# Performance work log

Measured on AMD Instinct MI355X. Metric: run time of the kernel, lower is better.

## Reference

```python
"""Hybrid decoder trunk: DEPTH layers of parallel head groups (dilated sliding-window attention + HGRN2 gated linear recurrence), memory cross-attention and squared-ReLU MLP.

Inputs:  x (BATCH, SEQ, D_MODEL), mem (BATCH, N_MEM, D_MODEL), per-layer parameters stacked on a leading DEPTH axis.
Output:  (BATCH, SEQ, D_MODEL).
"""
import math
import jax, jax.numpy as jnp
from jax import lax
import numpy as np

D_MODEL = 1024
BATCH = 32
SEQ = 2048
DEPTH = 2

N_MEM = 256
EPS = 1e-6
NEG = -1e30
F_MIN = 1e-12
ATT_HEADS = 8
ATT_HEAD_DIM = 64
ATT_W = ATT_HEADS * ATT_HEAD_DIM
DILATED_PATTERNS = ((128, 1), (512, 4), (2048, 16))
BLK = 128
HG_HEADS = 4
HG_HEAD_DIM = 128
HG_W = HG_HEADS * HG_HEAD_DIM
HG_CHUNK = 32
MIX_W = ATT_W + HG_W
IN_W = 3 * ATT_W + 4 * HG_W
MEM_HEADS = 4
MEM_HEAD_DIM = D_MODEL // MEM_HEADS
D_FF = 4 * D_MODEL


def rms_norm(x, g):
    xf = x.astype(jnp.float32)
    y = xf * lax.rsqrt(jnp.mean(xf * xf, axis=-1, keepdims=True) + EPS)
    return (y * g.astype(jnp.float32)).astype(x.dtype)


def dilated_branch(q, k, v, window, dilation, slopes):
    """Causal dilated sliding window. q,k,v: (B,S,H,E) float32.
    Query t attends to t, t-d, t-2d, ... down to t-window. Keys are gathered by stride:
    positions with equal residue mod d form a subsequence on which the pattern is a
    banded window of window//d steps, swept in blocks of BLK queries (current + previous block of keys).
    Returns normalised output (B,S,H,E) and log-sum-exp (B,S,H)."""
    B_, S_, H_, E_ = q.shape
    steps = window // dilation
    L = S_ // dilation
    nb = -(-L // BLK)
    Lp = nb * BLK

    def split(t):
        t = t.reshape(B_, L, dilation, H_, E_).transpose(0, 2, 3, 1, 4)
        t = jnp.pad(t, ((0, 0), (0, 0), (0, 0), (0, Lp - L), (0, 0)))
        return t.reshape(B_, dilation, H_, nb, BLK, E_)

    def with_prev(t):
        prev = jnp.pad(t, ((0, 0), (0, 0), (0, 0), (1, 0), (0, 0), (0, 0)))[:, :, :, :-1]
        return jnp.concatenate([prev, t], axis=-2)

    qb = split(q)
    kx = with_prev(split(k))
    vx = with_prev(split(v))
    s = jnp.einsum('bdhnqe,bdhnke->bdhnqk', qb, kx) * (1.0 / math.sqrt(E_))
    qi = jnp.arange(BLK)[:, None]
    kj = jnp.arange(2 * BLK)[None, :]
    step = qi + BLK - kj
    blk = jnp.arange(nb)[:, None, None]
    valid = (step >= 0) & (step <= steps) & (blk * BLK + kj - BLK >= 0)
    bias = -slopes[:, None, None, None] * (step * dilation).astype(jnp.float32)[None, None]
    s = jnp.where(valid, s + bias, NEG)
    lse = jax.nn.logsumexp(s, axis=-1)
    p = jnp.where(valid, jnp.exp(s - lse[..., None]), 0.0)
    o = jnp.einsum('bdhnqk,bdhnke->bdhnqe', p, vx)
    o = o.reshape(B_, dilation, H_, Lp, E_)[:, :, :, :L].transpose(0, 3, 1, 2, 4).reshape(B_, S_, H_, E_)
    lse = lse.reshape(B_, dilation, H_, Lp)[..., :L].transpose(0, 3, 1, 2).reshape(B_, S_, H_)
    return o, lse


def hgrn2_recurrence(q, f_logit, i, lb):
    """HGRN2: f = lb + (1-lb) sigmoid(f_logit); S_t = diag(f_t) S_{t-1} + (1-f_t) i_t^T; o_t = S_t^T q_t.
    q, f_logit, i: (B,S,H,K); lb: (H,K). Chunkwise: exact intra-chunk pairwise decays, scan over chunks."""
    B_, S_, H_, K_ = q.shape
    q = jax.nn.silu(q.astype(jnp.float32))
    i = i.astype(jnp.float32)
    fl = f_logit.astype(jnp.float32)
    f = lb + (1.0 - lb) * jax.nn.sigmoid(fl)
    log_f = jnp.log(jnp.maximum(f, F_MIN))
    k = (1.0 - lb) * jax.nn.sigmoid(-fl)
    n = S_ // HG_CHUNK

    def chunks(t):
        return t.reshape(B_, n, HG_CHUNK, H_, K_).transpose(1, 0, 3, 2, 4)

    qc, kc, vc, gc = chunks(q), chunks(k), chunks(i), chunks(log_f)
    bc = jnp.cumsum(gc, axis=-2)
    causal = jnp.tril(jnp.ones((HG_CHUNK, HG_CHUNK), dtype=bool))[:, :, None]

    def step(state, inp):
        qt, kt, vt, bt = inp
        diff = bt[..., :, None, :] - bt[..., None, :, :]
        decay = jnp.where(causal, jnp.exp(jnp.where(causal, diff, 0.0)), 0.0)
        scores = jnp.einsum('bhtk,bhsk,bhtsk->bhts', qt, kt, decay)
        o = jnp.einsum('bhts,bhsv->bhtv', scores, vt) + jnp.einsum('bhtk,bhkv->bhtv', qt * jnp.exp(bt), state)
        b_last = bt[..., -1:, :]
        state = jnp.exp(b_last[..., 0, :])[..., None] * state + jnp.einsum('bhsk,bhsv->bhkv', kt * jnp.exp(b_last - bt), vt)
        return state, o

    state0 = jnp.zeros((B_, H_, K_, K_), jnp.float32)
    _, o = lax.scan(step, state0, (qc, kc, vc, bc))
    return o.transpose(1, 0, 3, 2, 4).reshape(B_, S_, H_, K_)


def setup_inputs(seed: int = 0) -> dict:
    key = jax.random.key(seed)
    ks = jax.random.split(key, 20)
    f32 = jnp.float32

    def w(k, shape, fan_in):
        return jax.random.normal(k, shape, f32) * fan_in ** -0.5

    def gain(k, shape):
        return 1.0 + 0.02 * jax.random.normal(k, shape, f32)

    return {
        "x": jax.random.normal(ks[0], (BATCH, SEQ, D_MODEL), f32),
        "mem": jax.random.normal(ks[1], (BATCH, N_MEM, D_MODEL), f32),
        "norm1_g": gain(ks[2], (DEPTH, D_MODEL)),
        "w_in": w(ks[3], (DEPTH, D_MODEL, IN_W), D_MODEL),
        "attn_qn_g": gain(ks[4], (DEPTH, ATT_HEAD_DIM)),
        "attn_kn_g": gain(ks[5], (DEPTH, ATT_HEAD_DIM)),
        "hg_lb": 0.1 * jax.random.normal(ks[6], (DEPTH, HG_W), f32),
        "hg_onorm_g": gain(ks[7], (DEPTH, HG_W)),
        "w_out": w(ks[8], (DEPTH, MIX_W, D_MODEL), MIX_W),
        "norm2_g": gain(ks[9], (DEPTH, D_MODEL)),
        "mem_norm_g": gain(ks[10], (DEPTH, D_MODEL)),
        "w_mq": w(ks[11], (DEPTH, D_MODEL, D_MODEL), D_MODEL),
        "w_mkv": w(ks[12], (DEPTH, D_MODEL, 2 * D_MODEL), D_MODEL),
        "mq_norm_g": gain(ks[13], (DEPTH, MEM_HEAD_DIM)),
        "mk_norm_g": gain(ks[14], (DEPTH, MEM_HEAD_DIM)),
        "w_mo": w(ks[15], (DEPTH, D_MODEL, D_MODEL), D_MODEL),
        "norm3_g": gain(ks[16], (DEPTH, D_MODEL)),
        "w_ff1": w(ks[17], (DEPTH, D_MODEL, D_FF), D_MODEL),
        "w_ff2": w(ks[18], (DEPTH, D_FF, D_MODEL), D_FF),
    }


def reference(x, mem, norm1_g, w_in, attn_qn_g, attn_kn_g, hg_lb, hg_onorm_g, w_out,
              norm2_g, mem_norm_g, w_mq, w_mkv, mq_norm_g, mk_norm_g, w_mo,
              norm3_g, w_ff1, w_ff2):
    B_, S_, _ = x.shape
    f32 = jnp.float32
    slopes = jnp.exp2(-8.0 / ATT_HEADS * jnp.arange(1, ATT_HEADS + 1, dtype=f32))
    p_lb = jax.nn.softmax(hg_lb.astype(f32), axis=0)
    lower_bounds = jnp.cumsum(p_lb, axis=0) - p_lb[0:1]
    cuts = np.cumsum([ATT_W, ATT_W, ATT_W, HG_W, HG_W, HG_W]).tolist()

    for l in range(DEPTH):
        h = rms_norm(x, norm1_g[l])
        z = h @ w_in[l]
        qa, ka, va, qh, fh, ih, gh = jnp.split(z, cuts, axis=-1)
        qa = rms_norm(qa.reshape(B_, S_, ATT_HEADS, ATT_HEAD_DIM), attn_qn_g[l]).astype(f32)
        ka = rms_norm(ka.reshape(B_, S_, ATT_HEADS, ATT_HEAD_DIM), attn_kn_g[l]).astype(f32)
        va = va.reshape(B_, S_, ATT_HEADS, ATT_HEAD_DIM).astype(f32)
        outs, lses = [], []
        for window, dilation in DILATED_PATTERNS:
            o_b, lse_b = dilated_branch(qa, ka, va, window, dilation, slopes)
            outs.append(o_b)
            lses.append(lse_b)
        wts = jax.nn.softmax(jnp.stack(lses, axis=0), axis=0)
        ya = jnp.sum(wts[..., None] * jnp.stack(outs, axis=0), axis=0).reshape(B_, S_, ATT_W)

        hs = (B_, S_, HG_HEADS, HG_HEAD_DIM)
        oh = hgrn2_recurrence(qh.reshape(hs), fh.reshape(hs), ih.reshape(hs),
                              lower_bounds[l].reshape(HG_HEADS, HG_HEAD_DIM))
        oh = rms_norm(oh, hg_onorm_g[l].reshape(HG_HEADS, HG_HEAD_DIM)).reshape(B_, S_, HG_W)
        yh = oh * jax.nn.silu(gh.astype(f32))

        y = jnp.concatenate([ya, yh], axis=-1).astype(x.dtype) @ w_out[l]
        x = x + y

        h = rms_norm(x, norm2_g[l])
        mn = rms_norm(mem, mem_norm_g[l])
        qm = rms_norm((h @ w_mq[l]).reshape(B_, S_, MEM_HEADS, MEM_HEAD_DIM), mq_norm_g[l]).astype(f32)
        km, vm = jnp.split(mn @ w_mkv[l], 2, axis=-1)
        km = rms_norm(km.reshape(B_, -1, MEM_HEADS, MEM_HEAD_DIM), mk_norm_g[l]).astype(f32)
        vm = vm.reshape(B_, -1, MEM_HEADS, MEM_HEAD_DIM).astype(f32)
        sm = jnp.einsum('bshe,bmhe->bhsm', qm, km) * (1.0 / math.sqrt(MEM_HEAD_DIM))
        pm = jax.nn.softmax(sm, axis=-1)
        om = jnp.einsum('bhsm,bmhe->bshe', pm, vm).reshape(B_, S_, D_MODEL)
        x = x + om.astype(x.dtype) @ w_mo[l]

        h = rms_norm(x, norm3_g[l])
        u = jnp.square(jax.nn.relu(h @ w_ff1[l]))
        x = x + u @ w_ff2[l]
    return x
```

## Files before the change

### kernel.hip

```cpp
#include <hip/hip_runtime.h>
#include <hip/hip_cooperative_groups.h>
#include <cstdio>
#include <cstdint>
namespace cg = cooperative_groups;
namespace pg8 {
#define PG8_LAS __attribute__((address_space(3)))
typedef unsigned short bf16_t;
typedef short bf16x8 __attribute__((ext_vector_type(8)));
typedef float f32x4 __attribute__((ext_vector_type(4)));
typedef unsigned u32x4 __attribute__((ext_vector_type(4)));
constexpr int BM = 256, BK = 64, HALF = 128, HTB = HALF * BK * 2  , STAGE_BYTES = 8 * HTB, NXCD = 8, WGM = 8;

__host__ __device__ __forceinline__ int lds_byte(int r, int c) { const int st = (r >> 4) * 2 + (c >> 5), rr = r & 15, cc = c & 31, ob = rr * 64 + cc * 2; return st * 1024 + (ob ^ (((ob >> 9) & 1) << 5)); }
__host__ __device__ __forceinline__ void stage_rc(int b, int& R, int& C) { const int st = b / 1024, sb = b % 1024, swz = sb ^ (((sb >> 9) & 1) << 5); R = (st >> 1) * 16 + swz / 64; C = (st & 1) * 32 + (swz % 64) / 2; }
__host__ __device__ __forceinline__ int perm32(int rho) { const int n = rho >> 4, i = rho & 15; return 8 * (i >> 2) + 4 * n + (i & 3); }

struct Unit { int pm, pn; };
struct Gemm { const bf16_t* A; const bf16_t* Bt; int M, N, K; };

struct StaticOrder {
    int nM, nN, nwg, G, c;
    __host__ __device__ void init(int M, int N, int G_, int c_) { nM = M / BM; nN = N / BM; nwg = nM * nN; G = G_; c = c_; }
    __host__ __device__ bool next(int i, Unit& u) const {
        const long L = (long)i * G + c; if (L >= nwg) return false;
// ... 228 lines not shown
    const int nblk = N / 32, kb = item / nblk, nb = item % nblk, k0 = 64 * kb, n0 = 32 * nb;
#pragma unroll 8
    for (int i = 0; i < 32; ++i) { const int kk = 2 * i + (lane >> 5); scr[kk * 33 + (lane & 31)] = W[(size_t)(k0 + kk) * N + n0 + (lane & 31)] * (g ? g[k0 + kk] : 1.0f); }
    LDS_WAIT();
    const int c = lane & 7;
#pragma unroll
    for (int j = 0; j < 4; ++j) { const int n = (lane >> 3) + 8 * j; const LAS float* s = scr + (8 * c) * 33 + n;
        u32x4 o; o.x = pk2(s[0 * 33], s[1 * 33]); o.y = pk2(s[2 * 33], s[3 * 33]); o.z = pk2(s[4 * 33], s[5 * 33]); o.w = pk2(s[6 * 33], s[7 * 33]);
        *(u32x4*)(WT + (size_t)(n0 + n) * K + k0 + 8 * c) = o; }
    LDS_WAIT();
}
__device__ __forceinline__ void rms_row_1024(const float* xrow, const float* g, bf16_t* orow, int lane) {
    const f32x4* xr = (const f32x4*)xrow + lane; const f32x4* gr = (const f32x4*)g + lane;
    f32x4 v[4]; float s = 0.f;
#pragma unroll
    for (int j = 0; j < 4; ++j) { v[j] = xr[64 * j]; s += (v[j].x * v[j].x + v[j].y * v[j].y) + (v[j].z * v[j].z + v[j].w * v[j].w); }
    const float rstd = 1.0f / sqrtf(wave_sum(s) * (1.f / 1024.f) + EPS);
    u32x2* o8 = (u32x2*)orow + lane;
#pragma unroll
    for (int j = 0; j < 4; ++j) { const f32x4 gv = gr[64 * j]; u32x2 w; w.x = pk2(v[j].x * rstd * gv.x, v[j].y * rstd * gv.y); w.y = pk2(v[j].z * rstd * gv.z, v[j].w * rstd * gv.w); o8[64 * j] = w; }
}

__device__ __forceinline__ void prep_row_1024(const float* xrow, bf16_t* orow, float* ssp, int lane) {
    const f32x4* xr = (const f32x4*)xrow + lane;
    float s = 0.f; u32x2* o8 = (u32x2*)orow + lane;
#pragma unroll
    for (int j = 0; j < 4; ++j) { const f32x4 v = xr[64 * j]; s += (v.x * v.x + v.y * v.y) + (v.z * v.z + v.w * v.w);
        u32x2 w; w.x = pk2(v.x, v.y); w.y = pk2(v.z, v.w); o8[64 * j] = w; }
    s = wave_sum(s);
    if (lane == 0) *ssp = s;
}

struct AttnU { int b, h, p, d, r, n; };
__device__ __forceinline__ AttnU attn_decode(int u) {
    AttnU U; const int bh = u / 48, s48 = u % 48, idx = s48 & 15; U.b = bh >> 3; U.h = bh & 7; U.p = s48 >> 4;
    if (U.p == 0) { U.d = 1; U.r = 0; U.n = idx; } else if (U.p == 1) { U.d = 4; U.r = idx & 3; U.n = idx >> 2; } else { U.d = 16; U.r = idx; U.n = 0; }
    return U;
}
struct AttnRegs { u32x4 kw[4], vw[4], q0, q1; };
__device__ __forceinline__ void attn_load(AttnRegs& R, const bf16_t* Z, const AttnU& U, int tid) {
    const int wave = tid >> 6, lane = tid & 63, fr = lane & 15, fq = lane >> 4;
    const size_t rowbase = (size_t)U.b * SEQ;
#pragma unroll
    for (int it = 0; it < 4; ++it) {
        const int c = tid + 512 * it, row = c >> 3, ch = c & 7, lk = 128 * (U.n - 1) + row;
        R.kw[it] = (u32x4){0u, 0u, 0u, 0u}; R.vw[it] = (u32x4){0u, 0u, 0u, 0u};
        if (lk >= 0) { const bf16_t* zr = Z + (rowbase + (size_t)(lk * U.d + U.r)) * ZW + U.h * 64 + ch * 8; R.kw[it] = *(const u32x4*)(zr + 512); R.vw[it] = *(const u32x4*)(zr + 1024); }
    }
    const int qi = 16 * wave + fr, posq = (128 * U.n + qi) * U.d + U.r;
    const bf16_t* zq = Z + (rowbase + (size_t)posq) * ZW + U.h * 64;
    R.q0 = *(const u32x4*)(zq + fq * 8); R.q1 = *(const u32x4*)(zq + 32 + fq * 8);
}
__device__ __forceinline__ void attn_stage(LAS unsigned char* lds, const AttnRegs& R, const float* gq, const float* gk, int tid, bf16x8& Q0, bf16x8& Q1) {
    const int lane = tid & 63, fq = lane >> 4;
    LAS bf16_t* Ks = (LAS bf16_t*)lds; LAS bf16_t* Vt = (LAS bf16_t*)(lds + 36864);
#pragma unroll
    for (int it = 0; it < 4; ++it) {
        const int c = tid + 512 * it, row = c >> 3, ch = c & 7;
        const u32x4 vw = R.vw[it];
        float kf[8]; unpack8(R.kw[it], kf);
        float ss = 0.f;
#pragma unroll
        for (int e = 0; e < 8; ++e) ss += kf[e] * kf[e];
        ss = sum8_dpp(ss);
        const float rstd = __builtin_amdgcn_rsqf(ss * (1.f / 64.f) + EPS);
        const f32x4 g0 = *(const f32x4*)(gk + ch * 8), g1 = *(const f32x4*)(gk + ch * 8 + 4);
        kf[0] *= rstd * g0.x; kf[1] *= rstd * g0.y; kf[2] *= rstd * g0.z; kf[3] *= rstd * g0.w; kf[4] *= rstd * g1.x; kf[5] *= rstd * g1.y; kf[6] *= rstd * g1.z; kf[7] *= rstd * g1.w;
        *(LAS u32x4*)(Ks + row * 72 + ch * 8) = pack8(kf);
        LAS bf16_t* vt = Vt + (ch * 8) * 264 + 8 * ch + row;
        vt[0 * 264] = (bf16_t)(vw.x & 0xffffu); vt[1 * 264] = (bf16_t)(vw.x >> 16); vt[2 * 264] = (bf16_t)(vw.y & 0xffffu); vt[3 * 264] = (bf16_t)(vw.y >> 16);
        vt[4 * 264] = (bf16_t)(vw.z & 0xffffu); vt[5 * 264] = (bf16_t)(vw.z >> 16); vt[6 * 264] = (bf16_t)(vw.w & 0xffffu); vt[7 * 264] = (bf16_t)(vw.w >> 16);
    }
    float a[8], c[8]; unpack8(R.q0, a); unpack8(R.q1, c);
    float ss = 0.f;
#pragma unroll
    for (int e = 0; e < 8; ++e) ss += a[e] * a[e] + c[e] * c[e];
    ss += __shfl_xor(ss, 16); ss += __shfl_xor(ss, 32);
    const float sc = __builtin_amdgcn_rsqf(ss * (1.f / 64.f) + EPS) * (0.125f * LOG2E);
#pragma unroll
    for (int e = 0; e < 8; ++e) { a[e] *= sc * gq[fq * 8 + e]; c[e] *= sc * gq[32 + fq * 8 + e]; }
    Q0 = __builtin_bit_cast(bf16x8, pack8(a)); Q1 = __builtin_bit_cast(bf16x8, pack8(c));
}
__device__ __forceinline__ void attn_compute(LAS unsigned char* lds, const AttnU& U, const bf16x8 Q0, const bf16x8 Q1, bf16_t* OP, float* LSE, int tid) {
    const int wave = __builtin_amdgcn_readfirstlane(tid >> 6), lane = tid & 63, fr = lane & 15, fq = lane >> 4;
    const int b = U.b, h = U.h, p = U.p, d = U.d, r = U.r, n = U.n;
    LAS bf16_t* Ks = (LAS bf16_t*)lds;
    LAS bf16_t* Vt = (LAS bf16_t*)(lds + 36864);
    LAS bf16_t* Ps = (LAS bf16_t*)(lds + 70784) + wave * (16 * 168);
    const size_t rowbase = (size_t)b * SEQ;
    const int qi = 16 * wave + fr, posq = (128 * n + qi) * d + r;
    const int start = wave < 6 ? 16 * wave : 96, i0 = 16 * wave;
    const float slope2 = exp2f(-(float)(h + 1)) * (float)d * LOG2E;
    const float fbase = (float)(qi + 128 - start - 4 * fq);
    f32x4 S[10]; bool dead[10];
    float m = -1e30f;
#pragma unroll
    for (int t = 0; t < 10; ++t) {
        const int k0 = start + 16 * t;
        dead[t] = (k0 > i0 + 143) || (k0 + 15 < i0) || (n == 0 && k0 + 15 < 128);
        const bool full = (k0 >= i0 + 15) && (k0 + 15 <= i0 + 128) && (n > 0 || k0 >= 128);
        if (dead[t]) { S[t] = (f32x4){-1e30f, -1e30f, -1e30f, -1e30f}; }
        else {
            const LAS bf16_t* kp = Ks + (k0 + fr) * 72 + fq * 8;
            const bf16x8 a0 = *(const LAS bf16x8*)kp, a1 = *(const LAS bf16x8*)(kp + 32);
            f32x4 acc = (f32x4){0.f, 0.f, 0.f, 0.f};
            acc = MFMA16(a0, Q0, acc); acc = MFMA16(a1, Q1, acc);
            if (full) {
#pragma unroll
                for (int j = 0; j < 4; ++j) { const float v = acc[j] - slope2 * (fbase - (float)(16 * t + j)); acc[j] = v; m = fmaxf(m, v); }
            } else {
#pragma unroll
                for (int j = 0; j < 4; ++j) {
                    const int kj = k0 + 4 * fq + j, step = qi + 128 - kj, lk = 128 * (n - 1) + kj;
                    const bool valid = (step >= 0) && (step <= 128) && (lk >= 0);
                    const float v = valid ? acc[j] - slope2 * (float)step : -1e30f;
                    acc[j] = v; m = fmaxf(m, v);
                }
            }
            S[t] = acc;
        }
    }
    m = fmaxf(m, __shfl_xor(m, 16)); m = fmaxf(m, __shfl_xor(m, 32));
    float sum = 0.f;
#pragma unroll
    for (int t = 0; t < 10; ++t) {
        u32x2 w = (u32x2){0u, 0u};
        if (!dead[t]) {
            float pe[4];
#pragma unroll
            for (int j = 0; j < 4; ++j) { pe[j] = __builtin_amdgcn_exp2f(S[t][j] - m); sum += pe[j]; }
            w.x = pk2(pe[0], pe[1]); w.y = pk2(pe[2], pe[3]);
        }
        *(LAS u32x2*)(Ps + fr * 168 + 16 * t + 4 * fq) = w;
    }
    sum += __shfl_xor(sum, 16); sum += __shfl_xor(sum, 32);
    LDS_WAIT();
    f32x4 O[4];
#pragma unroll
    for (int dt = 0; dt < 4; ++dt) O[dt] = (f32x4){0.f, 0.f, 0.f, 0.f};
#pragma unroll
    for (int kc = 0; kc < 5; ++kc) {
        if (dead[2 * kc] && dead[2 * kc + 1]) continue;
        const bf16x8 pb = *(const LAS bf16x8*)(Ps + fr * 168 + 32 * kc + fq * 8);
#pragma unroll
        for (int dt = 0; dt < 4; ++dt) { const bf16x8 va = *(const LAS bf16x8*)(Vt + fr * 264 + 8 * (fr >> 3) + start + fq * 8 + dt * (16 * 264 + 16) + 32 * kc); O[dt] = MFMA16(va, pb, O[dt]); }
    }
    const float inv = __builtin_amdgcn_rcpf(sum);
    const size_t trow = rowbase + (size_t)posq;
    bf16_t* op = OP + ((size_t)p * T + trow) * 512 + h * 64 + 4 * fq;
#pragma unroll
    for (int dt = 0; dt < 4; ++dt) { u32x2 w; w.x = pk2(O[dt][0] * inv, O[dt][1] * inv); w.y = pk2(O[dt][2] * inv, O[dt][3] * inv); *(u32x2*)(op + 16 * dt) = w; }
    if (fq == 0) LSE[((size_t)p * T + trow) * 8 + h] = (m + __builtin_amdgcn_logf(sum)) * LN2;
}
constexpr int ATT_TK = 4;
__device__ __forceinline__ void attn_loop(LAS unsigned char* lds, const bf16_t* Z, bf16_t* OP, float* LSE, const float* gq, const float* gk, unsigned* ctr, int tid) {
    LAS int* sh = (LAS int*)(lds + LDS_BYTES - 64);
    __syncthreads();
    if (tid == 0) { const int a0 = (int)__hip_atomic_fetch_add(ctr, 1u, __ATOMIC_RELAXED, __HIP_MEMORY_SCOPE_AGENT), a1 = (int)__hip_atomic_fetch_add(ctr, 1u, __ATOMIC_RELAXED, __HIP_MEMORY_SCOPE_AGENT); sh[0] = a0; sh[1] = a1; }
    __syncthreads();
    int u_cur = ATT_TK * __builtin_amdgcn_readfirstlane(sh[0]), tk_nxt = __builtin_amdgcn_readfirstlane(sh[1]), tk_nn = 0;
    __syncthreads();
    AttnRegs R;
    if (u_cur < N_ATT_UNITS) { const AttnU U = attn_decode(u_cur); attn_load(R, Z, U, tid); }
    while (u_cur < N_ATT_UNITS) {
        const bool first = (u_cur % ATT_TK) == 0, last = (u_cur % ATT_TK) == ATT_TK - 1;
        const int u_nxt = last ? ATT_TK * tk_nxt : u_cur + 1;
        const AttnU U = attn_decode(u_cur);
        bf16x8 Q0, Q1;
        attn_stage(lds, R, gq, gk, tid, Q0, Q1);
        int nn = 0;
        if (first && tid == 0) nn = (int)__hip_atomic_fetch_add(ctr, 1u, __ATOMIC_RELAXED, __HIP_MEMORY_SCOPE_AGENT);
        if (u_nxt < N_ATT_UNITS) { const AttnU Un = attn_decode(u_nxt); attn_load(R, Z, Un, tid); }
        LDS_BARRIER();
        attn_compute(lds, U, Q0, Q1, OP, LSE, tid);
        if (first && tid == 0) sh[0] = nn;
        LDS_BARRIER();
        if (first) tk_nn = __builtin_amdgcn_readfirstlane(sh[0]);
        if (last) tk_nxt = tk_nn;
        u_cur = u_nxt;
    }
}

__device__ __forceinline__ void hgrn_unit(LAS unsigned char* lds, const bf16_t* Z, bf16_t* YM, const float* hg_lb, const float* gon, int layer, int u, int tid) {
    const int wave = __builtin_amdgcn_readfirstlane(tid >> 6), lane = tid & 63, fr = lane & 15, fq = lane >> 4;
    const int b = u >> 2, hh = u & 3, tt = tid >> 4, kg = (tid & 15) * 8;
    LAS float*  LG  = (LAS float*)lds;
    LAS bf16_t* QdS = (LAS bf16_t*)(lds + 16384);
    LAS bf16_t* KdS = (LAS bf16_t*)(lds + 25088);
    LAS bf16_t* QeS = (LAS bf16_t*)(lds + 33792);
    LAS bf16_t* KlT = (LAS bf16_t*)(lds + 42496);
    LAS bf16_t* iT  = (LAS bf16_t*)(lds + 52736);
    LAS bf16_t* ScS = (LAS bf16_t*)(lds + 62976);
    LAS bf16_t* StS = (LAS bf16_t*)(lds + 65536);
    LAS float*  DEC = (LAS float*)(lds + 100352);
    LAS float*  OS  = (LAS float*)(lds + 100864);
    LAS float*  LBS = (LAS float*)(lds + 117760);
    LAS float*  GOS = (LAS float*)(lds + 118272);
    if (tid < 128) { const int c = hh * 128 + tid; LBS[tid] = layer == 0 ? 0.f : 1.0f / (1.0f + __expf(hg_lb[c] - hg_lb[512 + c])); GOS[tid] = gon[c]; }
    for (int i = tid; i < 34816 / 4; i += 512) ((LAS unsigned*)(lds + 65536))[i] = 0u;
    f32x4 St[8];
#pragma unroll
    for (int kt = 0; kt < 8; ++kt) St[kt] = (f32x4){0.f, 0.f, 0.f, 0.f};
    __syncthreads();
    const bf16_t* zb = Z + ((size_t)b * SEQ) * ZW + hh * 128 + kg;
    u32x4 nq, nf, ni, ng;
    { const bf16_t* zr = zb + (size_t)tt * ZW; nq = *(const u32x4*)(zr + 1536); nf = *(const u32x4*)(zr + 2048); ni = *(const u32x4*)(zr + 2560); ng = *(const u32x4*)(zr + 3072); }
    for (int c = 0; c < 64; ++c) {
        const u32x4 cq = nq, cf = nf, ci = ni, cgt = ng;
        if (c + 1 < 64) { const bf16_t* zr = zb + (size_t)((c + 1) * 32 + tt) * ZW; nq = *(const u32x4*)(zr + 1536); nf = *(const u32x4*)(zr + 2048); ni = *(const u32x4*)(zr + 2560); ng = *(const u32x4*)(zr + 3072); }
        float qs[8], kk[8], bc[8];
        { float qv[8], fv[8]; unpack8(cq, qv); unpack8(cf, fv);
          const f32x4 lb0 = *(const LAS f32x4*)(LBS + kg), lb1 = *(const LAS f32x4*)(LBS + kg + 4);
          const float lbv[8] = {lb0.x, lb0.y, lb0.z, lb0.w, lb1.x, lb1.y, lb1.z, lb1.w};
#pragma unroll
          for (int e = 0; e < 8; ++e) {
              qs[e] = qv[e] * __builtin_amdgcn_rcpf(1.0f + __expf(-qv[e]));
              const float ef = __expf(-fv[e]), sg = __builtin_amdgcn_rcpf(1.0f + ef);
              const float f = lbv[e] + (1.0f - lbv[e]) * sg;
              float v = __logf(fmaxf(f, 1e-12f));
              kk[e] = (1.0f - lbv[e]) * ef * sg;
              const float x1 = __shfl_up(v, 16); if (fq >= 1) v += x1;
              const float x2 = __shfl_up(v, 32); if (fq >= 2) v += x2;
              bc[e] = v;
          } }
        if (fq == 3) { *(LAS f32x4*)(LG + wave * 128 + kg) = (f32x4){bc[0], bc[1], bc[2], bc[3]}; *(LAS f32x4*)(LG + wave * 128 + kg + 4) = (f32x4){bc[4], bc[5], bc[6], bc[7]}; }
        LDS_BARRIER();
        float bl[8], br[8];
#pragma unroll
        for (int e = 0; e < 8; ++e) { bl[e] = 0.f; br[e] = 0.f; }
#pragma unroll 1
        for (int w2 = 0; w2 < 8; ++w2) {
            const f32x4 v0 = *(const LAS f32x4*)(LG + w2 * 128 + kg), v1 = *(const LAS f32x4*)(LG + w2 * 128 + kg + 4);
            const float vv[8] = {v0.x, v0.y, v0.z, v0.w, v1.x, v1.y, v1.z, v1.w};
            const float inc = w2 < wave ? 1.f : 0.f;
#pragma unroll
            for (int e = 0; e < 8; ++e) { bl[e] += vv[e]; bc[e] += inc * vv[e]; }
            if (w2 == 3) {
#pragma unroll
                for (int e = 0; e < 8; ++e) br[e] = bl[e];
            }
        }
        {
            float qd[8], kd[8], qe[8], kl[8];
#pragma unroll
            for (int e = 0; e < 8; ++e) { qd[e] = qs[e] * __expf(bc[e] - br[e]); kd[e] = kk[e] * __expf(br[e] - bc[e]); qe[e] = qs[e] * __expf(bc[e]); kl[e] = kk[e] * __expf(bl[e] - bc[e]); }
            *(LAS u32x4*)(QdS + tt * 136 + kg) = pack8(qd);
            *(LAS u32x4*)(KdS + tt * 136 + kg) = pack8(kd);
            *(LAS u32x4*)(QeS + tt * 136 + kg) = pack8(qe);
            const u32x4 klw = pack8(kl);
            const int tsw = (((tt >> 3) ^ ((kg >> 3) & 3)) << 3) | (tt & 7);
            LAS bf16_t* kp = KlT + kg * 40 + tsw; LAS bf16_t* ip = iT + kg * 40 + tsw;
            kp[0 * 40] = (bf16_t)(klw.x & 0xffffu); kp[1 * 40] = (bf16_t)(klw.x >> 16); kp[2 * 40] = (bf16_t)(klw.y & 0xffffu); kp[3 * 40] = (bf16_t)(klw.y >> 16);
            kp[4 * 40] = (bf16_t)(klw.z & 0xffffu); kp[5 * 40] = (bf16_t)(klw.z >> 16); kp[6 * 40] = (bf16_t)(klw.w & 0xffffu); kp[7 * 40] = (bf16_t)(klw.w >> 16);
            ip[0 * 40] = (bf16_t)(ci.x & 0xffffu); ip[1 * 40] = (bf16_t)(ci.x >> 16); ip[2 * 40] = (bf16_t)(ci.y & 0xffffu); ip[3 * 40] = (bf16_t)(ci.y >> 16);
            ip[4 * 40] = (bf16_t)(ci.z & 0xffffu); ip[5 * 40] = (bf16_t)(ci.z >> 16); ip[6 * 40] = (bf16_t)(ci.w & 0xffffu); ip[7 * 40] = (bf16_t)(ci.w >> 16);
            if (tt == 0) { *(LAS f32x4*)(DEC + kg) = (f32x4){__expf(bl[0]), __expf(bl[1]), __expf(bl[2]), __expf(bl[3])}; *(LAS f32x4*)(DEC + kg + 4) = (f32x4){__expf(bl[4]), __expf(bl[5]), __expf(bl[6]), __expf(bl[7])}; }
        }
        LDS_BARRIER();
        if (wave < 4) {
            const int tr = wave >> 1, sc = wave & 1;
            f32x4 acc = (f32x4){0.f, 0.f, 0.f, 0.f};
#pragma unroll
            for (int ks = 0; ks < 4; ++ks) { const bf16x8 a = *(const LAS bf16x8*)(QdS + (16 * tr + fr) * 136 + 32 * ks + fq * 8), bb = *(const LAS bf16x8*)(KdS + (16 * sc + fr) * 136 + 32 * ks + fq * 8); acc = MFMA16(a, bb, acc); }
#pragma unroll
            for (int j = 0; j < 4; ++j) { const int t = 16 * tr + 4 * fq + j, s = 16 * sc + fr; ScS[t * 40 + s] = (bf16_t)f2bf(s <= t ? acc[j] : 0.f); }
        }
        f32x4 o0 = (f32x4){0.f, 0.f, 0.f, 0.f}, o1 = (f32x4){0.f, 0.f, 0.f, 0.f};
#pragma unroll
        for (int ks = 0; ks < 4; ++ks) {
            const bf16x8 bb = *(const LAS bf16x8*)(StS + (16 * wave + fr) * 136 + 32 * ks + fq * 8);
            const bf16x8 a0 = *(const LAS bf16x8*)(QeS + fr * 136 + 32 * ks + fq * 8), a1 = *(const LAS bf16x8*)(QeS + (16 + fr) * 136 + 32 * ks + fq * 8);
            o0 = MFMA16(a0, bb, o0); o1 = MFMA16(a1, bb, o1);
        }
        LDS_BARRIER();
        {
            const bf16x8 bb = *(const LAS bf16x8*)(iT + (16 * wave + fr) * 40 + ((fq ^ (((16 * wave + fr) >> 3) & 3)) << 3));
            const bf16x8 a0 = *(const LAS bf16x8*)(ScS + fr * 40 + fq * 8), a1 = *(const LAS bf16x8*)(ScS + (16 + fr) * 40 + fq * 8);
            o0 = MFMA16(a0, bb, o0); o1 = MFMA16(a1, bb, o1);
#pragma unroll
            for (int j = 0; j < 4; ++j) { OS[(4 * fq + j) * 132 + 16 * wave + fr] = o0[j]; OS[(16 + 4 * fq + j) * 132 + 16 * wave + fr] = o1[j]; }
#pragma unroll
            for (int kt = 0; kt < 8; ++kt) {
                const bf16x8 a = *(const LAS bf16x8*)(KlT + (16 * kt + fr) * 40 + ((fq ^ (((16 * kt + fr) >> 3) & 3)) << 3));
                const f32x4 dec = *(const LAS f32x4*)(DEC + 16 * kt + 4 * fq);
                f32x4 sv = St[kt] * dec; sv = MFMA16(a, bb, sv); St[kt] = sv;
                u32x2 w; w.x = pk2(sv[0], sv[1]); w.y = pk2(sv[2], sv[3]);
                *(LAS u32x2*)(StS + (16 * wave + fr) * 136 + 16 * kt + 4 * fq) = w;
            }
        }
        LDS_BARRIER();
        {
            const f32x4 x0 = *(const LAS f32x4*)(OS + tt * 132 + kg), x1 = *(const LAS f32x4*)(OS + tt * 132 + kg + 4);
            float ov[8] = {x0.x, x0.y, x0.z, x0.w, x1.x, x1.y, x1.z, x1.w};
            float ss = 0.f;
#pragma unroll
            for (int e = 0; e < 8; ++e) ss += ov[e] * ov[e];
            ss = sum16_dpp(ss);
            const float rstd = __builtin_amdgcn_rsqf(ss * (1.f / 128.f) + EPS);
            float gv[8]; unpack8(cgt, gv);
            const f32x4 go0 = *(const LAS f32x4*)(GOS + kg), go1 = *(const LAS f32x4*)(GOS + kg + 4);
            const float gov[8] = {go0.x, go0.y, go0.z, go0.w, go1.x, go1.y, go1.z, go1.w};
#pragma unroll
            for (int e = 0; e < 8; ++e) ov[e] = ov[e] * rstd * gov[e] * (gv[e] * __builtin_amdgcn_rcpf(1.0f + __expf(-gv[e])));
            *(u32x4*)(YM + ((size_t)b * SEQ + c * 32 + tt) * 1024 + 512 + hh * 128 + kg) = pack8(ov);
        }
    }
    __syncthreads();
}

__device__ __forceinline__ void xattn_ld(u32x4 (&pre)[8], const bf16_t* src, int tid) {
#pragma unroll
    for (int it = 0; it < 8; ++it) { const int c = tid + 512 * it, row = c >> 5, ch = c & 31; pre[it] = *(const u32x4*)(src + row * 256 + ch * 8); }
}
__device__ __forceinline__ void xattn_st(LAS bf16_t* dst, const u32x4 (&pre)[8], int tid) {
    int t_ = tid; asm volatile("" : "+v"(t_));
    LAS bf16_t* p = dst + (t_ >> 5) * 264 + (t_ & 31) * 8;
#pragma unroll
    for (int it = 0; it < 8; ++it) *(LAS u32x4*)(p + it * (16 * 264)) = pre[it];
}
__device__ __forceinline__ void xattn_q_frags(bf16x8 (&Q)[8], const bf16_t* qp, const float* gmq, int fq) {
    u32x4 qw[8]; float ss = 0.f;
#pragma unroll
    for (int ks = 0; ks < 8; ++ks) { qw[ks] = *(const u32x4*)(qp + 32 * ks); float f[8]; unpack8(qw[ks], f);
#pragma unroll
        for (int e = 0; e < 8; ++e) ss += f[e] * f[e]; }
    ss += __shfl_xor(ss, 16); ss += __shfl_xor(ss, 32);
    const float sc = __builtin_amdgcn_rsqf(ss * (1.f / 256.f) + EPS) * (0.0625f * LOG2E);
#pragma unroll
    for (int ks = 0; ks < 8; ++ks) { float f[8]; unpack8(qw[ks], f); const f32x4 g0 = *(const f32x4*)(gmq + 32 * ks + fq * 8), g1 = *(const f32x4*)(gmq + 32 * ks + fq * 8 + 4);
        f[0] *= sc * g0.x; f[1] *= sc * g0.y; f[2] *= sc * g0.z; f[3] *= sc * g0.w; f[4] *= sc * g1.x; f[5] *= sc * g1.y; f[6] *= sc * g1.z; f[7] *= sc * g1.w;
        Q[ks] = __builtin_bit_cast(bf16x8, pack8(f)); }
// ... 79 lines not shown
        LDS_BARRIER();
        xattn_pv_stage(SB1, P0a, P0b, P1a, P1b, inv0, inv1, o0 + 128, o1 + 128, fr, fq);
    }
}

#define XB_TMO      128
#define XB_XCNT(j)  (256  + 64 * (j))
#define XB_XSUB(j)  (1280 + 64 * (j))
#define XB_XGEN(j)  (2304 + 64 * (j))
#define XB_TOP      3328
#define XB_TOPGEN   3392
#define XCD_BAR_WORDS 3456
#define XB_SPIN_CAP (1u << 18)

__device__ __forceinline__ unsigned xb_ld(unsigned* p)              { return __hip_atomic_load(p, __ATOMIC_RELAXED, __HIP_MEMORY_SCOPE_AGENT); }
__device__ __forceinline__ unsigned xb_add(unsigned* p, unsigned v) { return __hip_atomic_fetch_add(p, v, __ATOMIC_RELAXED, __HIP_MEMORY_SCOPE_AGENT); }
__device__ __forceinline__ unsigned xb_xcc_id() { return (unsigned)__builtin_amdgcn_s_getreg((3 << 11) | 20) & 0xFu; }
#define XB_SPIN(cond, bar) do { unsigned _sp = 0; while (cond) { __builtin_amdgcn_s_sleep(1); \
    if ((++_sp & 255u) == 0u) { if (xb_ld(&(bar)[XB_TMO])) break; if (_sp > XB_SPIN_CAP) { atomicAdd(&(bar)[XB_TMO], 1u); break; } } } } while (0)

struct XcdBarrier {
    unsigned* bar; unsigned x;
    volatile LAS unsigned* st;
};

__device__ __forceinline__ XcdBarrier xcd_barrier_post(unsigned* bar, volatile LAS unsigned* st) {
    XcdBarrier b; b.bar = bar; b.x = xb_xcc_id(); b.st = st;
    if (threadIdx.x == 0) (void)xb_add(&bar[XB_XCNT(b.x)], 1u);
    return b;
}
__device__ __forceinline__ void xcd_barrier_complete(unsigned* bar, unsigned x, unsigned& nloc, unsigned& nx) {
    const unsigned G = gridDim.x * gridDim.y * gridDim.z;
    unsigned sum, cnt, mine, sp = 0u;
    for (;;) {
        sum = 0u; cnt = 0u; mine = 0u;
#pragma unroll
        for (unsigned j = 0; j < 16; ++j) { const unsigned c = xb_ld(&bar[XB_XCNT(j)]); sum += c; cnt += (c > 0u) ? 1u : 0u; mine = (j == x) ? c : mine; }
        if (sum == G) break;
        __builtin_amdgcn_s_sleep(1);
        if ((++sp & 255u) == 0u) { if (xb_ld(&bar[XB_TMO])) break; if (sp > XB_SPIN_CAP) { atomicAdd(&bar[XB_TMO], 1u); break; } }
    }
    nloc = mine > 0u ? mine : 1u; nx = cnt > 0u ? cnt : 1u;
}

__device__ __forceinline__ void xcd_barrier(const XcdBarrier& b) {
    asm volatile("s_waitcnt vmcnt(0)" ::: "memory");
    __syncthreads();
    if (threadIdx.x == 0) {
        unsigned* bar = b.bar;
        __builtin_amdgcn_s_waitcnt(0);
        unsigned nloc = b.st[0], nx = b.st[1];
        if (nloc == 0u) { xcd_barrier_complete(bar, b.x, nloc, nx); b.st[0] = nloc; b.st[1] = nx; }
        const unsigned old = xb_add(&bar[XB_XSUB(b.x)], 1u);
        const unsigned gen = old / nloc;
        if (old + 1u == (gen + 1u) * nloc) {
            __builtin_amdgcn_fence(__ATOMIC_RELEASE, "agent");
            asm volatile("s_waitcnt vmcnt(0)" ::: "memory");
            const unsigned og = xb_add(&bar[XB_TOP], 1u);
            const unsigned tg = og / nx;
            if (og + 1u == (tg + 1u) * nx) xb_add(&bar[XB_TOPGEN], 1u);
            else XB_SPIN(xb_ld(&bar[XB_TOPGEN]) == tg, bar);
            __builtin_amdgcn_fence(__ATOMIC_ACQUIRE, "agent");
            xb_add(&bar[XB_XGEN(b.x)], 1u);
            asm volatile("s_waitcnt vmcnt(0)" ::: "memory");
        } else {
            XB_SPIN(xb_ld(&bar[XB_XGEN(b.x)]) == gen, bar);
            __builtin_amdgcn_fence(__ATOMIC_ACQUIRE, "agent");
            asm volatile("s_waitcnt vmcnt(0)" ::: "memory");
        }
    }
    __syncthreads();
}

constexpr int N_PHASES = 4 + 18;
__global__ void __launch_bounds__(512, 2) mega_fwd(Params P) {
    extern __shared__ __attribute__((aligned(16))) unsigned char smem[];
    LAS unsigned char* lds = (LAS unsigned char*)smem;
    cg::grid_group grid = cg::this_grid();
    if (threadIdx.x < 8) ((LAS unsigned*)(lds + LDS_BYTES - 32))[threadIdx.x] = 0u;
    __syncthreads();
    const XcdBarrier xbar = xcd_barrier_post((unsigned*)(P.ws + WS_CTL) + CW_BAR, (volatile LAS unsigned*)(lds + LDS_BYTES - 32));
    grid.sync();
    for (int ph = 0; ph < N_PHASES; ++ph) {
        int tid_ = threadIdx.x, bid_ = blockIdx.x; asm volatile("" : "+v"(tid_)); asm volatile("" : "+s"(bid_));
        const int tid = tid_, bid = bid_, lane = tid & 63, wave = __builtin_amdgcn_readfirstlane(tid >> 6);
        const int G = gridDim.x, gw = bid * 8 + wave, NGW = G * 8;
        const int gtid = bid * 512 + tid, NGT = G * 512;
        unsigned char* ws = P.ws;
        bf16_t* Xb = (bf16_t*)(ws + WS_H); bf16_t* ZU = (bf16_t*)(ws + WS_ZU); bf16_t* YM = (bf16_t*)(ws + WS_YM); bf16_t* QM = (bf16_t*)(ws + WS_QM);
        bf16_t* OP = (bf16_t*)((unsigned char*)P.out + OUT_OP); float* LSE = (float*)((unsigned char*)P.out + OUT_LSE);
        bf16_t* MN = (bf16_t*)(ws + WS_MN); bf16_t* KVT = (bf16_t*)(ws + WS_KVT);
        const float* x_in = P.in[0]; float* X = P.out;
        bool is_gemm = false;
        pg8::Gemm gj{nullptr, nullptr, 0, 0, 0};
        pg8::EpiDyn E{0, true, nullptr, 0, nullptr, nullptr, nullptr};
        float* SS = (float*)(ws + WS_SS);
        if (ph == 0) {
            LAS float* scr = (LAS float*)(lds + wave * 16384);
            constexpr int NI_IN = 16 * 112, NI_SQ = 16 * 32, NI_MKV = 16 * 64, NI_FF1 = 16 * 128, NI_FF2 = 64 * 32;
            constexpr int NI_LAYER = NI_IN + 3 * NI_SQ + NI_MKV + NI_FF1 + NI_FF2;
            for (int it = gw; it < 2 * NI_LAYER; it += NGW) {
                const int l = it / NI_LAYER; int r = it % NI_LAYER;
                unsigned char* wb = ws + WS_WB + (size_t)l * WB_LAYER;
                if (r < NI_IN) { transpose_item(P.in[3] + (size_t)l * 1024 * 3584, 1024, 3584, (bf16_t*)(wb + WB_IN), scr, r, lane, P.in[2] + l * 1024); continue; } r -= NI_IN;
                if (r < NI_SQ) { transpose_item(P.in[8] + (size_t)l * 1024 * 1024, 1024, 1024, (bf16_t*)(wb + WB_OUT), scr, r, lane); continue; } r -= NI_SQ;
                if (r < NI_SQ) { transpose_item(P.in[11] + (size_t)l * 1024 * 1024, 1024, 1024, (bf16_t*)(wb + WB_MQ), scr, r, lane, P.in[9] + l * 1024); continue; } r -= NI_SQ;
                if (r < NI_MKV) { transpose_item(P.in[12] + (size_t)l * 1024 * 2048, 1024, 2048, (bf16_t*)(wb + WB_MKV), scr, r, lane); continue; } r -= NI_MKV;
                if (r < NI_SQ) { transpose_item(P.in[15] + (size_t)l * 1024 * 1024, 1024, 1024, (bf16_t*)(wb + WB_MO), scr, r, lane); continue; } r -= NI_SQ;
                if (r < NI_FF1) { transpose_item(P.in[17] + (size_t)l * 1024 * 4096, 1024, 4096, (bf16_t*)(wb + WB_FF1), scr, r, lane, P.in[16] + l * 1024); continue; } r -= NI_FF1;
                transpose_item(P.in[18] + (size_t)l * 4096 * 1024, 4096, 1024, (bf16_t*)(wb + WB_FF2), scr, r, lane);
            }
            for (int it = gw; it < 2 * NMEMROWS; it += NGW) { const int l = it / NMEMROWS, row = it % NMEMROWS; rms_row_1024(P.in[1] + (size_t)row * 1024, P.in[10] + l * 1024, MN + ((size_t)l * NMEMROWS + row) * 1024, lane); }
            for (int row = gw; row < T; row += NGW) prep_row_1024(x_in + (size_t)row * 1024, Xb + (size_t)row * 1024, SS + row, lane);
        } else if (ph <= 2) {
            const int l = ph - 1;
            gj = pg8::Gemm{MN + (size_t)l * NMEMROWS * 1024, (const bf16_t*)(ws + WS_WB + (size_t)l * WB_LAYER + WB_MKV), NMEMROWS, 2048, 1024};
            E = pg8::EpiDyn{0, true, KVT + (size_t)l * NMEMROWS * 2048, 2048, nullptr, nullptr, nullptr, nullptr, 0};
            is_gemm = true;
        } else if (ph == 3) {
            for (int it = gw; it < 2 * NMEMROWS * 4; it += NGW) {
                const int l = it / (NMEMROWS * 4), rem = it % (NMEMROWS * 4), row = rem >> 2, h = rem & 3;
                const bf16_t* src = KVT + ((size_t)l * NMEMROWS + row) * 2048 + h * 256 + lane * 4;
                const u32x2 w = *(const u32x2*)src;
                float f0 = bflo(w.x), f1 = bfhi(w.x), f2 = bflo(w.y), f3 = bfhi(w.y);
                const float rstd = 1.0f / sqrtf(wave_sum(f0 * f0 + f1 * f1 + f2 * f2 + f3 * f3) * (1.f / 256.f) + EPS);
                const f32x4 gv = *(const f32x4*)(P.in[14] + l * 256 + lane * 4);
                u32x2 o; o.x = pk2(f0 * rstd * gv.x, f1 * rstd * gv.y); o.y = pk2(f2 * rstd * gv.z, f3 * rstd * gv.w);
                bf16_t* dst = (bf16_t*)(ws + WS_KM + (size_t)l * KM_LAYER) + ((size_t)((row >> 8) * 4 + h) * 256 + (row & 255)) * 256 + lane * 4;
                *(u32x2*)dst = o;
            }
            for (int it = gtid; it < 2 * 32 * 4 * 32 * 256; it += NGT) {
                const int dd = it & 255, mg = (it >> 8) & 31, h = (it >> 13) & 3, b = (it >> 15) & 31, l = it >> 20;
                const bf16_t* src = KVT + ((size_t)l * NMEMROWS + b * 256 + mg * 8) * 2048 + 1024 + h * 256 + dd;
                u32x4 o;
                o.x = (unsigned)src[0 * 2048] | ((unsigned)src[1 * 2048] << 16); o.y = (unsigned)src[2 * 2048] | ((unsigned)src[3 * 2048] << 16);
                o.z = (unsigned)src[4 * 2048] | ((unsigned)src[5 * 2048] << 16); o.w = (unsigned)src[6 * 2048] | ((unsigned)src[7 * 2048] << 16);
                bf16_t* dst = (bf16_t*)(ws + WS_KM + (size_t)l * KM_LAYER + VT_OFF) + ((size_t)(b * 4 + h) * 256 + dd) * 256 + mg * 8;
                *(u32x4*)dst = o;
            }
        } else {
            const int l = (ph - 4) / 9, k = (ph - 4) % 9;
            const unsigned char* wb = ws + WS_WB + (size_t)l * WB_LAYER;
            const float* xcur = (l == 0) ? x_in : X;
            float* ssl = SS + (size_t)(3 * l) * T;
            if (k == 0) {
                gj = pg8::Gemm{Xb, (const bf16_t*)(wb + WB_IN), T, ZW, 1024}; E = pg8::EpiDyn{0, true, ZU, ZW, ssl, nullptr, nullptr, nullptr, 0}; is_gemm = true;
            } else if (k == 1) {
#if SKIP_HGRN
                for (int it = gtid; it < T * 64; it += NGT) { const int t = it >> 6, c8 = it & 63; *(u32x4*)(YM + (size_t)t * 1024 + 512 + c8 * 8) = (u32x4){0u, 0u, 0u, 0u}; }
#else
                for (int u = bid; u < 128; u += G) hgrn_unit(lds, ZU, YM, P.in[6], P.in[7] + l * 512, l, u, tid);
#endif
                int tid2 = tid; asm volatile("" : "+v"(tid2));
                if (!SKIP_ATTN) attn_loop(lds, ZU, OP, LSE, P.in[4] + l * 64, P.in[5] + l * 64, (unsigned*)(ws + WS_CTL) + 64 * (1 + l), tid2);
            } else if (k == 2) {
                for (int it = gtid; it < T * 64; it += NGT) {
                    const int t = it >> 6, c8 = it & 63, h = c8 >> 3;
                    if (SKIP_ATTN) { *(u32x4*)(YM + (size_t)t * 1024 + c8 * 8) = (u32x4){0u, 0u, 0u, 0u}; continue; }
                    const float l0 = LSE[((size_t)0 * T + t) * 8 + h], l1 = LSE[((size_t)1 * T + t) * 8 + h], l2 = LSE[((size_t)2 * T + t) * 8 + h];
                    const float mx = fmaxf(l0, fmaxf(l1, l2));
                    float w0 = __expf(l0 - mx), w1 = __expf(l1 - mx), w2 = __expf(l2 - mx);
                    const float inv = 1.0f / (w0 + w1 + w2); w0 *= inv; w1 *= inv; w2 *= inv;
                    float a[8], bq[8], cq[8];
                    unpack8(*(const u32x4*)(OP + ((size_t)0 * T + t) * 512 + c8 * 8), a);
                    unpack8(*(const u32x4*)(OP + ((size_t)1 * T + t) * 512 + c8 * 8), bq);
                    unpack8(*(const u32x4*)(OP + ((size_t)2 * T + t) * 512 + c8 * 8), cq);
#pragma unroll
                    for (int e = 0; e < 8; ++e) a[e] = w0 * a[e] + w1 * bq[e] + w2 * cq[e];
                    *(u32x4*)(YM + (size_t)t * 1024 + c8 * 8) = pack8(a);
                }
            } else if (k == 3) {
                gj = pg8::Gemm{YM, (const bf16_t*)(wb + WB_OUT), T, 1024, 1024}; E = pg8::EpiDyn{1, true, Xb, 1024, nullptr, ssl + T, nullptr, nullptr, 0}; is_gemm = true;
            } else if (k == 4) {
                gj = pg8::Gemm{Xb, (const bf16_t*)(wb + WB_MQ), T, 1024, 1024}; E = pg8::EpiDyn{0, true, QM, 1024, ssl + T, nullptr, nullptr, nullptr, 0}; is_gemm = true;
            } else if (k == 5) {
                const bf16_t* KM = (const bf16_t*)(ws + WS_KM + (size_t)l * KM_LAYER); const bf16_t* VT = (const bf16_t*)(ws + WS_KM + (size_t)l * KM_LAYER + VT_OFF);
#if SKIP_XATTN
                for (int it = gtid; it < T * 128; it += NGT) *(u32x4*)(YM + (size_t)it * 8) = (u32x4){0u, 0u, 0u, 0u};
#else
                xattn_phase(lds, QM, KM, VT, YM, P.in[13] + l * 256, bid, G, tid);
                __syncthreads();
#endif
            } else if (k == 6) {
                gj = pg8::Gemm{YM, (const bf16_t*)(wb + WB_MO), T, 1024, 1024}; E = pg8::EpiDyn{1, true, Xb, 1024, nullptr, ssl + 2 * T, nullptr, nullptr, 0}; is_gemm = true;
            } else if (k == 7) {
                gj = pg8::Gemm{Xb, (const bf16_t*)(wb + WB_FF1), T, DFF, 1024}; E = pg8::EpiDyn{2, true, ZU, DFF, ssl + 2 * T, nullptr, nullptr, nullptr, 0}; is_gemm = true;
            } else {
                gj = pg8::Gemm{ZU, (const bf16_t*)(wb + WB_FF2), T, 1024, DFF};
                E = pg8::EpiDyn{1, true, Xb, 1024, nullptr, l == 0 ? SS + (size_t)3 * T : nullptr, l == 1 ? X : nullptr, nullptr, 0}; is_gemm = true;
            }
        }
        if (is_gemm) {
            pg8::StaticOrder S; S.init(gj.M, gj.N, G, bid);
            if (E.ssin != nullptr) {
                pg8::Unit u0;
                if (S.next(0, u0)) {
                    LAS float* RS = (LAS float*)(lds + 131072);
                    for (int i = tid; i < 2048; i += 512) { const int pmx = u0.pm + 8 * (i >> 8); if (pmx < S.nM) RS[i] = 1.0f / sqrtf(E.ssin[pmx * 256 + (i & 255)] * (1.f / 1024.f) + EPS); }
                    E.rs = RS; E.pm0 = u0.pm;
                }
                __syncthreads();
            }
            pg8::gemm_phase<pg8::EpiDyn, pg8::StaticOrder, true, true>(lds, gj, S, E);
        }
        if (ph + 1 < N_PHASES) {
            asm volatile("s_waitcnt vmcnt(0) lgkmcnt(0)" ::: "memory");
            __syncthreads();
            xcd_barrier(xbar);
        }
    }
}

extern "C" void kernel_launch(void* const* d_in, const int* in_sizes, int n_in, void* d_out, int out_size, void* d_ws, size_t ws_size, hipStream_t stream) {
    static int grid = 0;
    if (grid == 0) {
        if (n_in != 19 || in_sizes[0] != T * DM || out_size != T * DM || ws_size < WS_END) {
            fprintf(stderr, "kernel_launch: unexpected shapes: n_in %d in0 %d out %d ws %zu (need %zu)\n", n_in, n_in > 0 ? in_sizes[0] : -1, out_size, ws_size, (size_t)WS_END);
            grid = -1; return;
        }
        int dev = 0, cus = 0, per_cu = 0;
        hipGetDevice(&dev);
        hipDeviceGetAttribute(&cus, hipDeviceAttributeMultiprocessorCount, dev);
        hipFuncSetAttribute((const void*)mega_fwd, hipFuncAttributeMaxDynamicSharedMemorySize, LDS_BYTES);
        hipOccupancyMaxActiveBlocksPerMultiprocessor(&per_cu, (const void*)mega_fwd, 512, LDS_BYTES);
        if (per_cu < 1) { fprintf(stderr, "kernel_launch: occupancy query returned %d\n", per_cu); per_cu = 1; }
        grid = cus * per_cu;
        (void)hipGetLastError();
    }
    if (grid < 0) return;
    hipMemsetAsync((char*)d_ws + WS_CTL, 0, CTL_BYTES, stream);
    Params p{};
    for (int i = 0; i < 19; ++i) p.in[i] = (const float*)d_in[i];
    p.out = (float*)d_out; p.ws = (unsigned char*)d_ws;
    void* args[] = {&p};
    hipError_t e = hipLaunchCooperativeKernel((const void*)mega_fwd, dim3(grid), dim3(512), args, LDS_BYTES, stream);
    if (e != hipSuccess) fprintf(stderr, "cooperative launch failed: %s (grid %d)\n", hipGetErrorString(e), grid);
}
```

Baseline: 5.669 ms.

## Partition attention work queue into per-XCD ticket counters with work stealing

Replaces the single global atomic ticket counter for attention units with eight per-XCD counters. Each XCD's blocks first drain units from their own partition, which is interleaved in 48-unit groups, and then steal from the other queues in order. The intent is to reduce contention on one atomic and to keep each XCD's work on localized data for better L2 reuse. In exchange it adds more atomic traffic when stealing, and it depends on new counter offsets in the workspace being zeroed.

Result: no change. 5.668 ms (-0.0%).

```diff
diff --git a/kernel.hip b/kernel.hip
--- a/kernel.hip
+++ b/kernel.hip
@@ -404,31 +404,47 @@
     for (int dt = 0; dt < 4; ++dt) { u32x2 w; w.x = pk2(O[dt][0] * inv, O[dt][1] * inv); w.y = pk2(O[dt][2] * inv, O[dt][3] * inv); *(u32x2*)(op + 16 * dt) = w; }
     if (fq == 0) LSE[((size_t)p * T + trow) * 8 + h] = (m + __builtin_amdgcn_logf(sum)) * LN2;
 }
-constexpr int ATT_TK = 4;
-__device__ __forceinline__ void attn_loop(LAS unsigned char* lds, const bf16_t* Z, bf16_t* OP, float* LSE, const float* gq, const float* gk, unsigned* ctr, int tid) {
+constexpr int ATT_TK = 4, ATT_Q_TICKETS = (N_ATT_UNITS / 8) / ATT_TK;
+__device__ __forceinline__ int att_unit_base(int q, int t) { const int j = ATT_TK * t; return (8 * (j / 48) + q) * 48 + (j % 48); }
+__device__ __forceinline__ unsigned* att_ctr(unsigned* ctrs, int q) { return ctrs + 64 * q; }
+__device__ __forceinline__ int att_resolve(unsigned* ctrs, int xcc, int& qoff, int t) {
+    for (;;) {
+        if (qoff < 8 && t < ATT_Q_TICKETS) return att_unit_base((xcc + qoff) & 7, t);
+        if (++qoff >= 8) return N_ATT_UNITS;
+        t = (int)__hip_atomic_fetch_add(att_ctr(ctrs, (xcc + qoff) & 7), 1u, __ATOMIC_RELAXED, __HIP_MEMORY_SCOPE_AGENT);
+    }
+}
+__device__ __forceinline__ void attn_loop(LAS unsigned char* lds, const bf16_t* Z, bf16_t* OP, float* LSE, const float* gq, const float* gk, unsigned* ctrs, int xcc, int tid) {
     LAS int* sh = (LAS int*)(lds + LDS_BYTES - 64);
+    int qoff = 0;
     __syncthreads();
-    if (tid == 0) { const int a0 = (int)__hip_atomic_fetch_add(ctr, 1u, __ATOMIC_RELAXED, __HIP_MEMORY_SCOPE_AGENT), a1 = (int)__hip_atomic_fetch_add(ctr, 1u, __ATOMIC_RELAXED, __HIP_MEMORY_SCOPE_AGENT); sh[0] = a0; sh[1] = a1; }
+    if (tid == 0) {
+        const int t0 = (int)__hip_atomic_fetch_add(att_ctr(ctrs, xcc & 7), 1u, __ATOMIC_RELAXED, __HIP_MEMORY_SCOPE_AGENT);
+        const int u0 = att_resolve(ctrs, xcc, qoff, t0);
+        const int t1 = qoff < 8 ? (int)__hip_atomic_fetch_add(att_ctr(ctrs, (xcc + qoff) & 7), 1u, __ATOMIC_RELAXED, __HIP_MEMORY_SCOPE_AGENT) : ATT_Q_TICKETS;
+        const int u1 = att_resolve(ctrs, xcc, qoff, t1);
+        sh[0] = u0; sh[1] = u1;
+    }
     __syncthreads();
-    int u_cur = ATT_TK * __builtin_amdgcn_readfirstlane(sh[0]), tk_nxt = __builtin_amdgcn_readfirstlane(sh[1]), tk_nn = 0;
+    int u_cur = __builtin_amdgcn_readfirstlane(sh[0]), ub_nxt = __builtin_amdgcn_readfirstlane(sh[1]), ub_nn = N_ATT_UNITS;
     __syncthreads();
     AttnRegs R;
     if (u_cur < N_ATT_UNITS) { const AttnU U = attn_decode(u_cur); attn_load(R, Z, U, tid); }
     while (u_cur < N_ATT_UNITS) {
         const bool first = (u_cur % ATT_TK) == 0, last = (u_cur % ATT_TK) == ATT_TK - 1;
-        const int u_nxt = last ? ATT_TK * tk_nxt : u_cur + 1;
+        const int u_nxt = last ? ub_nxt : u_cur + 1;
         const AttnU U = attn_decode(u_cur);
         bf16x8 Q0, Q1;
         attn_stage(lds, R, gq, gk, tid, Q0, Q1);
-        int nn = 0;
-        if (first && tid == 0) nn = (int)__hip_atomic_fetch_add(ctr, 1u, __ATOMIC_RELAXED, __HIP_MEMORY_SCOPE_AGENT);
+        int nn = ATT_Q_TICKETS;
+        if (first && tid == 0 && qoff < 8) nn = (int)__hip_atomic_fetch_add(att_ctr(ctrs, (xcc + qoff) & 7), 1u, __ATOMIC_RELAXED, __HIP_MEMORY_SCOPE_AGENT);
         if (u_nxt < N_ATT_UNITS) { const AttnU Un = attn_decode(u_nxt); attn_load(R, Z, Un, tid); }
         LDS_BARRIER();
         attn_compute(lds, U, Q0, Q1, OP, LSE, tid);
-        if (first && tid == 0) sh[0] = nn;
+        if (first && tid == 0) sh[0] = att_resolve(ctrs, xcc, qoff, nn);
         LDS_BARRIER();
-        if (first) tk_nn = __builtin_amdgcn_readfirstlane(sh[0]);
-        if (last) tk_nxt = tk_nn;
+        if (first) ub_nn = __builtin_amdgcn_readfirstlane(sh[0]);
+        if (last) ub_nxt = ub_nn;
         u_cur = u_nxt;
     }
 }
@@ -814,7 +830,7 @@
                 for (int u = bid; u < 128; u += G) hgrn_unit(lds, ZU, YM, P.in[6], P.in[7] + l * 512, l, u, tid);
 #endif
                 int tid2 = tid; asm volatile("" : "+v"(tid2));
-                if (!SKIP_ATTN) attn_loop(lds, ZU, OP, LSE, P.in[4] + l * 64, P.in[5] + l * 64, (unsigned*)(ws + WS_CTL) + 64 * (1 + l), tid2);
+                if (!SKIP_ATTN) attn_loop(lds, ZU, OP, LSE, P.in[4] + l * 64, P.in[5] + l * 64, (unsigned*)(ws + WS_CTL) + 64 * (8 + 8 * l), (int)(xbar.x & 7u), tid2);
             } else if (k == 2) {
                 for (int it = gtid; it < T * 64; it += NGT) {
                     const int t = it >> 6, c8 = it & 63, h = c8 >> 3;
```
